# Kernel optimization log

Hardware: AMD Instinct MI355X
Metric: run time of the kernel (lower is better)

## Reference

```python
import math
import jax
import jax.numpy as jnp
from jax import lax

D_MODEL = 2048
BATCH = 4
SEQ = 8192
DEPTH = 4

GRID_W = 64
CTX_LEN = 256
N_BRANCH = 4
D_BRANCH = D_MODEL // N_BRANCH
CHUNK = 128
GMLP_GROUPS = 4
GMLP_GW = D_BRANCH // GMLP_GROUPS
CONV_W = 31
HEAD_DIM = 64
N_Q_HEADS = D_BRANCH // HEAD_DIM
N_KV_HEADS = 2
Q_PER_KV = N_Q_HEADS // N_KV_HEADS
WINDOW = 128
BLOCK = 128
ROPE_BASE = 10000.0
S5_GW = 16
S5_GROUPS = D_BRANCH // S5_GW
S5_STATE = 64
D_FF = 4 * D_MODEL
N_MOD = 6
EPS = 1e-6
NEG_INF = -1e30
COLS_A = 2 * D_BRANCH
COLS_B = 2 * D_BRANCH
COLS_Q = N_Q_HEADS * HEAD_DIM
COLS_KV = N_KV_HEADS * HEAD_DIM
COLS_D = D_BRANCH
IN_COLS = COLS_A + COLS_B + COLS_Q + 2 * COLS_KV + COLS_D


def rms_norm(x, g):
    xf = x.astype(jnp.float32)
    y = xf * lax.rsqrt(jnp.mean(xf * xf, axis=-1, keepdims=True) + EPS)
    return (y * g.astype(jnp.float32)).astype(x.dtype)


def layer_norm(x, g, b):
    xf = x.astype(jnp.float32)
    xc = xf - jnp.mean(xf, axis=-1, keepdims=True)
    var = jnp.mean(xc * xc, axis=-1, keepdims=True)
    return (xc * lax.rsqrt(var + EPS) * g.astype(jnp.float32) + b.astype(jnp.float32)).astype(x.dtype)


def rope_1d(x, pos):
    d = x.shape[-1]
    inv = ROPE_BASE ** (-jnp.arange(0, d, 2, dtype=jnp.float32) / d)
    ang = pos.astype(jnp.float32)[:, None] * inv[None, :]
    cos = jnp.cos(ang)[:, None, :]
    sin = jnp.sin(ang)[:, None, :]
    xf = x.astype(jnp.float32)
    x1, x2 = xf[..., : d // 2], xf[..., d // 2:]
    return jnp.concatenate([x1 * cos - x2 * sin, x1 * sin + x2 * cos], axis=-1).astype(x.dtype)


def axial_rope(x, row, col):
    half = HEAD_DIM // 2
    return jnp.concatenate([rope_1d(x[..., :half], row), rope_1d(x[..., half:], col)], axis=-1)


def split_in(z):
    parts = []
    start = 0
    for width in (COLS_A, COLS_B, COLS_Q, COLS_KV, COLS_KV, COLS_D):
        parts.append(z[..., start:start + width])
        start += width
    return parts


def gmlp_chunk_mix(za, ln_g, ln_b, w_s, b_s):
    za = jax.nn.gelu(za)
    u, v = jnp.split(za, 2, axis=-1)
    v = layer_norm(v, ln_g, ln_b)
    B, L, _ = v.shape
    vb = v.reshape(B, L // CHUNK, CHUNK, GMLP_GROUPS, GMLP_GW)
    mixed = jnp.einsum('gpq,bnqgc->bnpgc', w_s, vb) + b_s.T[None, None, :, :, None]
    return u * mixed.reshape(B, L, D_BRANCH)


def conformer_conv(zb, w_dw, b_dw, ln_g, ln_b):
    a, g = jnp.split(zb, 2, axis=-1)
    y = a * jax.nn.sigmoid(g)
    y = lax.conv_general_dilated(
        y, w_dw[:, None, :], window_strides=(1,), padding=[(CONV_W // 2, CONV_W // 2)],
        dimension_numbers=('NWC', 'WIO', 'NWC'), feature_group_count=D_BRANCH) + b_dw
    return jax.nn.silu(layer_norm(y, ln_g, ln_b))


def windowed_attention(q, k, v, kc, vc, sink):
    B, S = q.shape[:2]
    nb = S // BLOCK
    scale = HEAD_DIM ** -0.5
    qb = q.reshape(B, nb, BLOCK, N_KV_HEADS, Q_PER_KV, HEAD_DIM)

    def band(t):
        tp = jnp.pad(t, ((0, 0), (BLOCK, BLOCK), (0, 0), (0, 0)))
        tp = tp.reshape(B, nb + 2, BLOCK, N_KV_HEADS, HEAD_DIM)
        return jnp.concatenate([tp[:, :-2], tp[:, 1:-1], tp[:, 2:]], axis=2)

    kb, vb = band(k), band(v)
    blk = jnp.arange(nb)[:, None, None]
    qpos = blk * BLOCK + jnp.arange(BLOCK)[None, :, None]
    kpos = (blk - 1) * BLOCK + jnp.arange(3 * BLOCK)[None, None, :]
    allowed = (jnp.abs(qpos - kpos) <= WINDOW) & (kpos >= 0) & (kpos < S)
    s_loc = jnp.einsum('bnqhgd,bnkhd->bnhgqk', qb, kb, preferred_element_type=jnp.float32) * scale
    s_loc = jnp.where(allowed[None, :, None, None], s_loc, NEG_INF)
    s_ctx = jnp.einsum('bnqhgd,bchd->bnhgqc', qb, kc, preferred_element_type=jnp.float32) * scale
    sink_col = jnp.broadcast_to(sink.astype(jnp.float32).reshape(1, 1, N_KV_HEADS, Q_PER_KV, 1, 1),
                                s_loc.shape[:-1] + (1,))
    p = jax.nn.softmax(jnp.concatenate([s_loc, s_ctx, sink_col], axis=-1), axis=-1)
    n_loc = 3 * BLOCK
    n_ctx = kc.shape[1]
    p_loc = p[..., :n_loc].astype(v.dtype)
    p_ctx = p[..., n_loc:n_loc + n_ctx].astype(v.dtype)
    o = (jnp.einsum('bnhgqk,bnkhd->bnqhgd', p_loc, vb)
         + jnp.einsum('bnhgqc,bchd->bnqhgd', p_ctx, vc))
    return o.reshape(B, S, N_Q_HEADS * HEAD_DIM)


def context_attention(qc, kc, vc, sink):
    B, C = qc.shape[:2]
    scale = HEAD_DIM ** -0.5
    qg = qc.reshape(B, C, N_KV_HEADS, Q_PER_KV, HEAD_DIM)
    s = jnp.einsum('bqhgd,bkhd->bhgqk', qg, kc, preferred_element_type=jnp.float32) * scale
    sink_col = jnp.broadcast_to(sink.astype(jnp.float32).reshape(1, N_KV_HEADS, Q_PER_KV, 1, 1),
                                s.shape[:-1] + (1,))
    p = jax.nn.softmax(jnp.concatenate([s, sink_col], axis=-1), axis=-1)
    o = jnp.einsum('bhgqk,bkhd->bqhgd', p[..., :C].astype(vc.dtype), vc)
    return o.reshape(B, C, N_Q_HEADS * HEAD_DIM)


def s5_discretise(a_re, a_im, log_step, b_re, b_im):
    lam = lax.complex(a_re.astype(jnp.float32), a_im.astype(jnp.float32))
    dt = jnp.exp(log_step.astype(jnp.float32))[:, None]
    log_lbar = lam * dt
    lbar = jnp.exp(log_lbar)
    b = lax.complex(b_re.astype(jnp.float32), b_im.astype(jnp.float32))
    bbar = ((lbar - 1.0) / lam)[..., None] * b
    return log_lbar, lbar, bbar


def _ssm_combine(left, right):
    a1, b1 = left
    a2, b2 = right
    return a1 * a2, a2 * b1 + b2


def s5_scan(u, disc, s0):
    log_lbar, lbar, bbar = disc
    bu = jnp.einsum('blgc,gpc->blgp', u.astype(jnp.float32).astype(jnp.complex64), bbar)
    a = jnp.broadcast_to(lbar, bu.shape)
    _, s = lax.associative_scan(_ssm_combine, (a, bu), axis=1)
    if s0 is not None:
        steps = jnp.arange(1, u.shape[1] + 1, dtype=jnp.float32)
        s = s + jnp.exp(log_lbar[None] * steps[:, None, None])[None] * s0[:, None]
    return s


def s5_readout(u, s_f, s_b, c_re, c_im, d_skip, w_glu):
    cf = lax.complex(c_re[0].astype(jnp.float32), c_im[0].astype(jnp.float32))
    cb = lax.complex(c_re[1].astype(jnp.float32), c_im[1].astype(jnp.float32))
    y = (jnp.einsum('gcp,blgp->blgc', cf, s_f) + jnp.einsum('gcp,blgp->blgc', cb, s_b)).real
    B, L = u.shape[:2]
    y = y.reshape(B, L, D_BRANCH) + d_skip.astype(jnp.float32) * u.reshape(B, L, D_BRANCH).astype(jnp.float32)
    y = jax.nn.gelu(y).astype(u.dtype)
    a, g = jnp.split(y @ w_glu, 2, axis=-1)
    return a * jax.nn.sigmoid(g)


def merge_branches(h, branches, w_br, w_gate, b_gate, w_out):
    merged = None
    for kb, br in enumerate(branches):
        term = jax.nn.sigmoid(h @ w_gate[kb] + b_gate[kb]) * (br @ w_br[kb])
        merged = term if merged is None else merged + term
    return merged @ w_out


def sq_relu_mlp(h, w1, w2):
    return jnp.square(jax.nn.relu(h @ w1)) @ w2


def setup_inputs(seed: int = 0) -> dict:
    key = jax.random.key(seed)
    keys = jax.random.split(key, 40)

    def nrm(i, shape, s):
        return jax.random.normal(keys[i], shape, jnp.float32) * s

    L, D, G, P = DEPTH, D_MODEL, S5_GROUPS, S5_STATE
    n_idx = jnp.arange(P, dtype=jnp.float32)
    return {
        'x': nrm(0, (BATCH, SEQ, D), 1.0),
        'c': nrm(1, (BATCH, D), 1.0),
        'ctx': nrm(2, (BATCH, CTX_LEN, D), 1.0),
        'c_ctx': nrm(3, (D,), 1.0),
        'w_mod': nrm(4, (L, D, N_MOD * D), 0.5 * D ** -0.5),
        'b_mod': nrm(5, (L, N_MOD * D), 0.02),
        'norm1_g': 1.0 + nrm(6, (L, D), 0.02),
        'norm2_g': 1.0 + nrm(7, (L, D), 0.02),
        'w_in': nrm(8, (L, D, IN_COLS), D ** -0.5),
        'gmlp_ln_g': 1.0 + nrm(9, (L, D_BRANCH), 0.02),
        'gmlp_ln_b': nrm(10, (L, D_BRANCH), 0.02),
        'gmlp_ws': nrm(11, (L, GMLP_GROUPS, CHUNK, CHUNK), CHUNK ** -0.5),
        'gmlp_bs': 1.0 + nrm(12, (L, GMLP_GROUPS, CHUNK), 0.02),
        'conv_w': nrm(13, (L, CONV_W, D_BRANCH), CONV_W ** -0.5),
        'conv_b': nrm(14, (L, D_BRANCH), 0.02),
        'conv_ln_g': 1.0 + nrm(15, (L, D_BRANCH), 0.02),
        'conv_ln_b': nrm(16, (L, D_BRANCH), 0.02),
        'attn_sink': nrm(17, (L, N_Q_HEADS), 0.5),
        's5_a_re': -0.5 + nrm(18, (L, 2, G, P), 0.01),
        's5_a_im': math.pi * n_idx + nrm(19, (L, 2, G, P), 0.01),
        's5_log_step': jax.random.uniform(keys[20], (L, 2, G), jnp.float32, math.log(1e-3), math.log(1e-1)),
        's5_b_re': nrm(21, (L, G, P, S5_GW), (2 * S5_GW) ** -0.5),
        's5_b_im': nrm(22, (L, G, P, S5_GW), (2 * S5_GW) ** -0.5),
        's5_c_re': nrm(23, (L, 2, G, S5_GW, P), 0.25),
        's5_c_im': nrm(24, (L, 2, G, S5_GW, P), 0.25),
        's5_d': nrm(25, (L, D_BRANCH), 0.5),
        's5_w_glu': nrm(26, (L, D_BRANCH, 2 * D_BRANCH), D_BRANCH ** -0.5),
        'w_branch': nrm(27, (L, N_BRANCH, D_BRANCH, D), D_BRANCH ** -0.5),
        'w_gate': nrm(28, (L, N_BRANCH, D, D), D ** -0.5),
        'b_gate': nrm(29, (L, N_BRANCH, D), 0.02),
        'w_out': nrm(30, (L, D, D), D ** -0.5),
        'w_ff1': nrm(31, (L, D, D_FF), D ** -0.5),
        'w_ff2': nrm(32, (L, D_FF, D), D_FF ** -0.5),
        'final_g': 1.0 + nrm(33, (D,), 0.02),
    }


def reference(x, c, ctx, c_ctx, w_mod, b_mod, norm1_g, norm2_g, w_in,
              gmlp_ln_g, gmlp_ln_b, gmlp_ws, gmlp_bs,
              conv_w, conv_b, conv_ln_g, conv_ln_b,
              attn_sink,
              s5_a_re, s5_a_im, s5_log_step, s5_b_re, s5_b_im, s5_c_re, s5_c_im, s5_d, s5_w_glu,
              w_branch, w_gate, b_gate, w_out, w_ff1, w_ff2, final_g):
    B, S, _ = x.shape
    n_ctx = ctx.shape[1]
    rows = S // GRID_W
    row = jnp.repeat(jnp.arange(rows), GRID_W)
    col = jnp.tile(jnp.arange(GRID_W), rows)
    cond_x = jax.nn.silu(c)
    cond_c = jax.nn.silu(c_ctx)
    for l in range(DEPTH):
        mod_x = (cond_x @ w_mod[l] + b_mod[l])[:, None, :]
        mod_c = cond_c @ w_mod[l] + b_mod[l]
        shift1, scale1, gate1, shift2, scale2, gate2 = jnp.split(mod_x, N_MOD, axis=-1)
        cshift1, cscale1, cgate1, cshift2, cscale2, cgate2 = jnp.split(mod_c, N_MOD, axis=-1)
        disc_f = s5_discretise(s5_a_re[l, 0], s5_a_im[l, 0], s5_log_step[l, 0], s5_b_re[l], s5_b_im[l])
        disc_b = s5_discretise(s5_a_re[l, 1], s5_a_im[l, 1], s5_log_step[l, 1], s5_b_re[l], s5_b_im[l])

# ... rest of the reference not shown
```

## Files before the change

kernel.hip:

```cpp
#include <hip/hip_runtime.h>
#include <cstdio>
#include <cstdint>
#define USE_XCD_BAR 1


#define ECR 7

namespace pg8 {
#define PG8_LAS __attribute__((address_space(3)))
typedef unsigned short bf16_t;
typedef short bf16x8 __attribute__((ext_vector_type(8)));
typedef float f32x4 __attribute__((ext_vector_type(4)));
typedef unsigned u32x4 __attribute__((ext_vector_type(4)));
constexpr int BM = 256, BK = 64, HALF = 128, HTB = HALF * BK * 2  , STAGE_BYTES = 8 * HTB, NXCD = 8, WGM = 8;

__host__ __device__ __forceinline__ int lds_byte(int r, int c) { const int st = (r >> 4) * 2 + (c >> 5), rr = r & 15, cc = c & 31, ob = rr * 64 + cc * 2; return st * 1024 + (ob ^ (((ob >> 9) & 1) << 5)); }
__host__ __device__ __forceinline__ void stage_rc(int b, int& R, int& C) { const int st = b / 1024, sb = b % 1024, swz = sb ^ (((sb >> 9) & 1) << 5); R = (st >> 1) * 16 + swz / 64; C = (st & 1) * 32 + (swz % 64) / 2; }
__host__ __device__ __forceinline__ int perm32(int rho) { const int n = rho >> 4, i = rho & 15; return 8 * (i >> 2) + 4 * n + (i & 3); }

struct Unit { int pm, pn, kb; };
struct Gemm { const bf16_t* A; const bf16_t* Bt; int M, N, K, pad; size_t sA, sB; };

struct StaticOrder {
    int nM, nN, nwg, G, c;
// ... 354 lines not shown
}
__device__ __forceinline__ void norm_rows(const PA& a, int layer, int which, int gw, int NGW, int lane, int nrows) {
    const float* ng = a.in(which == 1 ? I_N1G : I_N2G) + layer * D;
    bf16* H = (bf16*)(a.ws() + WS_H);
    const float* mvb = (const float*)(a.ws() + WS_MOD) + (size_t)(layer * 5) * 12288 + (which == 1 ? 0 : 3) * D;
    f32x4 ca[8], cb[8]; int cur = -1;
#pragma unroll 1
    for (int r0 = gw; r0 < nrows; r0 += 3 * NGW) {
        f32x4 v[3][8]; float ss[3];
#pragma unroll
        for (int q = 0; q < 3; ++q) { const int r = r0 + q * NGW; const int rr = r < nrows ? r : r0; const f32x4* xr = (const f32x4*)xrow_src(a, layer, which, rr) + lane; ss[q] = 0.f;
#pragma unroll
            for (int j = 0; j < 8; ++j) v[q][j] = xr[64 * j]; }
#pragma unroll
        for (int q = 0; q < 3; ++q) {
#pragma unroll
            for (int j = 0; j < 8; ++j) ss[q] += (v[q][j].x * v[q][j].x + v[q][j].y * v[q][j].y) + (v[q][j].z * v[q][j].z + v[q][j].w * v[q][j].w); }
#pragma unroll
        for (int q = 0; q < 3; ++q) ss[q] = wave_sum(ss[q]);
#pragma unroll
        for (int q = 0; q < 3; ++q) { const int r = r0 + q * NGW; if (r < nrows) {
            const float rs = 1.f / sqrtf(ss[q] * (1.f / D) + EPS);
            const int s = r < NLAT ? (r >> 13) : 4;
            if (s != cur) { cur = s; const float* mv = mvb + (size_t)s * 12288;
#pragma unroll
                for (int j = 0; j < 8; ++j) { const int col = (lane + 64 * j) * 4; ca[j] = *(const f32x4*)(ng + col) * (*(const f32x4*)(mv + D + col) + 1.f); cb[j] = *(const f32x4*)(mv + col); } }
            u32x2* o8 = (u32x2*)(H + (size_t)r * D) + lane;
#pragma unroll
            for (int j = 0; j < 8; ++j) { const f32x4 y = (v[q][j] * rs) * ca[j] + cb[j]; o8[64 * j] = (u32x2){pk2(y.x, y.y), pk2(y.z, y.w)}; } } }
    }
}

__device__ __forceinline__ void norm_ctx_rows(const PA& a, int layer, int gw, int NGW, int lane) {
    const float* ng = a.in(I_N1G) + layer * D; bf16* H = (bf16*)(a.ws() + WS_H);
    const float* mv = (const float*)(a.ws() + WS_MOD) + (size_t)(layer * 5 + 4) * 12288;
    const float* g2 = (const float*)(a.ws() + WS_MOD) + (size_t)((layer - 1) * 5 + 4) * 12288 + 5 * D;
    const float* part = (const float*)(a.ws() + WS_PART);
    for (int rc = gw; rc < NCTX; rc += NGW) {
        f32x4* xr = (f32x4*)(a.ws() + WS_XC + (size_t)rc * D * 4) + lane; f32x4 v[8]; float ss = 0.f;
#pragma unroll
        for (int j = 0; j < 8; ++j) { const int col = (lane + 64 * j) * 4; const float* pp = part + (size_t)rc * D + col;
            const f32x4 p = ((*(const f32x4*)pp + *(const f32x4*)(pp + (size_t)NCTX * D)) + *(const f32x4*)(pp + (size_t)2 * NCTX * D)) + *(const f32x4*)(pp + (size_t)3 * NCTX * D);
            v[j] = xr[64 * j] + *(const f32x4*)(g2 + col) * p; xr[64 * j] = v[j];
            ss += (v[j].x * v[j].x + v[j].y * v[j].y) + (v[j].z * v[j].z + v[j].w * v[j].w); }
        const float sm = wave_sum(ss); if (lane == 0) ((float*)(a.ws() + WS_RS1))[NLAT + rc] = 1.f / sqrtf(sm * (1.f / D) + EPS);
        u32x2* o8 = (u32x2*)(H + (size_t)(NLAT + rc) * D) + lane;
#pragma unroll
        for (int j = 0; j < 8; ++j) { const int col = (lane + 64 * j) * 4;
            const f32x4 y = v[j] * *(const f32x4*)(ng + col) * (*(const f32x4*)(mv + D + col) + 1.f);
            o8[64 * j] = (u32x2){pk2(y.x, y.y), pk2(y.z, y.w)}; }
    }
}

__device__ __forceinline__ void merge_ctx_rows(const PA& a, int gw, int NGW, int lane) {
    const float* part = (const float*)(a.ws() + WS_PART); bf16* MGp = (bf16*)(a.ws() + WS_MG);
    for (int rc = gw; rc < NCTX; rc += NGW) {
        u32x2* o8 = (u32x2*)(MGp + (size_t)(NLAT + rc) * D) + lane; f32x4 v[8];
#pragma unroll
        for (int j = 0; j < 8; ++j) { const int col = (lane + 64 * j) * 4; const float* pp = part + (size_t)rc * D + col;
            v[j] = ((*(const f32x4*)pp + *(const f32x4*)(pp + (size_t)NCTX * D)) + *(const f32x4*)(pp + (size_t)2 * NCTX * D)) + *(const f32x4*)(pp + (size_t)3 * NCTX * D); }
#pragma unroll
        for (int j = 0; j < 8; ++j) o8[64 * j] = (u32x2){pk2(v[j].x, v[j].y), pk2(v[j].z, v[j].w)};
    }
}
__device__ __forceinline__ void outproj_ctx_rows(const PA& a, int layer, int gw, int NGW, int lane) {
    const float* ng = a.in(I_N2G) + layer * D; bf16* H = (bf16*)(a.ws() + WS_H);
    const float* mv = (const float*)(a.ws() + WS_MOD) + (size_t)(layer * 5 + 4) * 12288;
    const float* part = (const float*)(a.ws() + WS_PART);
    const float* srcb = layer == 0 ? a.in(I_CTX) : (const float*)(a.ws() + WS_XC);
    for (int rc = gw; rc < NCTX; rc += NGW) {
        const f32x4* xs = (const f32x4*)(srcb + (size_t)rc * D) + lane; f32x4* xr = (f32x4*)(a.ws() + WS_XC + (size_t)rc * D * 4) + lane; f32x4 v[8]; float ss = 0.f;
#pragma unroll
        for (int j = 0; j < 8; ++j) { const int col = (lane + 64 * j) * 4; const float* pp = part + (size_t)rc * D + col;
            const f32x4 p = ((*(const f32x4*)pp + *(const f32x4*)(pp + (size_t)NCTX * D)) + *(const f32x4*)(pp + (size_t)2 * NCTX * D)) + *(const f32x4*)(pp + (size_t)3 * NCTX * D);
            v[j] = xs[64 * j] + *(const f32x4*)(mv + 2 * D + col) * p; }
#pragma unroll
        for (int j = 0; j < 8; ++j) { xr[64 * j] = v[j]; ss += (v[j].x * v[j].x + v[j].y * v[j].y) + (v[j].z * v[j].z + v[j].w * v[j].w); }
        const float sm = wave_sum(ss); if (lane == 0) ((float*)(a.ws() + WS_RS2))[NLAT + rc] = 1.f / sqrtf(sm * (1.f / D) + EPS);
        u32x2* o8 = (u32x2*)(H + (size_t)(NLAT + rc) * D) + lane;
#pragma unroll
        for (int j = 0; j < 8; ++j) { const int col = (lane + 64 * j) * 4;
            const f32x4 y = v[j] * *(const f32x4*)(ng + col) * (*(const f32x4*)(mv + 4 * D + col) + 1.f);
            o8[64 * j] = (u32x2){pk2(y.x, y.y), pk2(y.z, y.w)}; }
    }
}

__device__ __forceinline__ void final_rows(const PA& a, int gw, int NGW, int lane) {
    const float* fg = a.in(I_FINALG);
#pragma unroll 1
    for (int r0 = gw; r0 < NLAT; r0 += 2 * NGW) {
        f32x4 v[2][8]; float ss[2];
#pragma unroll
        for (int q = 0; q < 2; ++q) { const int r = r0 + q * NGW; const int rr = r < NLAT ? r : r0; const f32x4* xr = (const f32x4*)(a.out() + (size_t)rr * D) + lane; ss[q] = 0.f;
#pragma unroll
            for (int j = 0; j < 8; ++j) v[q][j] = xr[64 * j]; }
#pragma unroll
        for (int q = 0; q < 2; ++q) {
#pragma unroll
            for (int j = 0; j < 8; ++j) ss[q] += (v[q][j].x * v[q][j].x + v[q][j].y * v[q][j].y) + (v[q][j].z * v[q][j].z + v[q][j].w * v[q][j].w); }
#pragma unroll
        for (int q = 0; q < 2; ++q) ss[q] = wave_sum(ss[q]);
#pragma unroll
        for (int q = 0; q < 2; ++q) { const int r = r0 + q * NGW; if (r < NLAT) { const float rs = 1.f / sqrtf(ss[q] * (1.f / D) + EPS); f32x4* xw = (f32x4*)(a.out() + (size_t)r * D) + lane;
#pragma unroll
            for (int j = 0; j < 8; ++j) { const int col = (lane + 64 * j) * 4; xw[64 * j] = v[q][j] * rs * *(const f32x4*)(fg + col); } } }
    }
}

__device__ __forceinline__ void rs2_rows(const PA& a, int gtid, int nthr, int nrows, size_t rs_off = WS_RS2) {
    const f32x4* ps = (const f32x4*)(a.ws() + WS_PS); float* rs = (float*)(a.ws() + rs_off);
    for (int r = gtid; r < nrows; r += nthr) { float s = 0.f;
#pragma unroll
        for (int j = 0; j < 8; ++j) { const f32x4 p = ps[(size_t)r * 8 + j]; s += (p.x + p.y) + (p.z + p.w); }
        rs[r] = 1.f / sqrtf(s * (1.f / D) + EPS); }
}
__device__ __forceinline__ void shw_rows(const PA& a, int l, int shidx, const bf16* W, int N, float* out, const float* bias, LAS unsigned char* lds, int tid, int gw, int NGW) {
    LAS float* sh = (LAS float*)lds; const int lane = tid & 63;
// ... 102 lines not shown
    __device__ __forceinline__ void operator()(const f32x4 (&acc)[2][2][4][2], const Unit& un, int wr, int wc, int fr, int fq) const {
        const int rbase = un.pm * 256 + wr * 64 + fr, cw = un.pn * 256 + wc * 32 + 8 * fq;
        f32x4 b0[2], b1[2];
#pragma unroll
        for (int bj = 0; bj < 2; ++bj) { b0[bj] = ACT == 0 ? *(const f32x4*)(bias + cw + bj * 128) : (f32x4){0.f, 0.f, 0.f, 0.f}; b1[bj] = ACT == 0 ? *(const f32x4*)(bias + cw + bj * 128 + 4) : (f32x4){0.f, 0.f, 0.f, 0.f}; }
        EPI_LOOP { const int row = rbase + ai * 128 + m * 16, col = cw + bj * 128; f32x4 v0 = acc[ai][bj][m][0], v1 = acc[ai][bj][m][1];
            if (ACT == 0) { v0 += b0[bj]; v1 += b1[bj];
                v0 = (f32x4){sigmoidf_(v0.x), sigmoidf_(v0.y), sigmoidf_(v0.z), sigmoidf_(v0.w)}; v1 = (f32x4){sigmoidf_(v1.x), sigmoidf_(v1.y), sigmoidf_(v1.z), sigmoidf_(v1.w)}; }
            else { v0 = __builtin_elementwise_max(v0, (f32x4){0.f, 0.f, 0.f, 0.f}); v1 = __builtin_elementwise_max(v1, (f32x4){0.f, 0.f, 0.f, 0.f}); v0 = v0 * v0; v1 = v1 * v1; }
            u32x4 w; w.x = pk2(v0.x, v0.y); w.y = pk2(v0.z, v0.w); w.z = pk2(v1.x, v1.y); w.w = pk2(v1.z, v1.w);
            *(u32x4*)(o + (size_t)row * ldc + col) = w; }
    }
};
struct EpiGate {
    static constexpr bool PERM = true, AFTER_DRAIN = false;
    bf16* o; const float* rs; const float* shw;
    __device__ __forceinline__ void operator()(const f32x4 (&acc)[2][2][4][2], const Unit& un, int wr, int wc, int fr, int fq) const {
        const int rbase = un.pm * 256 + wr * 64 + fr, cw = un.pn * 256 + wc * 32 + 8 * fq;
        const int slot = un.pm < (NLAT / 256) ? (un.pm >> 5) : 4; const float* sw = shw + (size_t)slot * DFF;
        f32x4 s0[2], s1[2]; float rr[2][4];
#pragma unroll
        for (int bj = 0; bj < 2; ++bj) { s0[bj] = *(const f32x4*)(sw + cw + bj * 128); s1[bj] = *(const f32x4*)(sw + cw + bj * 128 + 4); }
#pragma unroll
        for (int ai = 0; ai < 2; ++ai)
#pragma unroll
            for (int m = 0; m < 4; ++m) rr[ai][m] = rs[rbase + ai * 128 + m * 16];
        EPI_LOOP { const int row = rbase + ai * 128 + m * 16, col = cw + bj * 128; const float r = rr[ai][m];
            f32x4 v0 = acc[ai][bj][m][0] * r + s0[bj], v1 = acc[ai][bj][m][1] * r + s1[bj];
            v0 = (f32x4){sigmoidf_(v0.x), sigmoidf_(v0.y), sigmoidf_(v0.z), sigmoidf_(v0.w)}; v1 = (f32x4){sigmoidf_(v1.x), sigmoidf_(v1.y), sigmoidf_(v1.z), sigmoidf_(v1.w)};
            u32x4 w; w.x = pk2(v0.x, v0.y); w.y = pk2(v0.z, v0.w); w.z = pk2(v1.x, v1.y); w.w = pk2(v1.z, v1.w);
            *(u32x4*)(o + (size_t)row * DFF + col) = w; }
    }
};
struct EpiMerge {
    static constexpr bool PERM = true, AFTER_DRAIN = false;
    const bf16* gate; bf16* mg;
    __device__ __forceinline__ void operator()(const f32x4 (&acc)[2][2][4][2], const Unit& un, int wr, int wc, int fr, int fq) const {
        const int rbase = un.pm * 256 + wr * 64 + fr, cw = un.pn * 256 + wc * 32 + 8 * fq, kb = un.kb;
#pragma unroll
        for (int ai = 0; ai < 2; ++ai) {
            u32x4 ga_[4][2], pa_[4][2];
#pragma unroll
            for (int m = 0; m < 4; ++m)
#pragma unroll
                for (int bj = 0; bj < 2; ++bj) { const int row = rbase + ai * 128 + m * 16, col = cw + bj * 128; ga_[m][bj] = *(const u32x4*)(gate + (size_t)row * DFF + kb * D + col);
                    pa_[m][bj] = kb > 0 ? *(const u32x4*)(mg + (size_t)row * D + col) : (u32x4){0u, 0u, 0u, 0u}; }
#pragma unroll
            for (int m = 0; m < 4; ++m)
#pragma unroll
                for (int bj = 0; bj < 2; ++bj) { const int row = rbase + ai * 128 + m * 16, col = cw + bj * 128; const f32x4 v0 = acc[ai][bj][m][0], v1 = acc[ai][bj][m][1]; const u32x4 gw = ga_[m][bj], pm = pa_[m][bj];
                    const f32x4 r0 = (f32x4){bflo(gw.x) * v0.x, bfhi(gw.x) * v0.y, bflo(gw.y) * v0.z, bfhi(gw.y) * v0.w} + (f32x4){bflo(pm.x), bfhi(pm.x), bflo(pm.y), bfhi(pm.y)};
                    const f32x4 r1 = (f32x4){bflo(gw.z) * v1.x, bfhi(gw.z) * v1.y, bflo(gw.w) * v1.z, bfhi(gw.w) * v1.w} + (f32x4){bflo(pm.z), bfhi(pm.z), bflo(pm.w), bfhi(pm.w)};
                    u32x4 w; w.x = pk2(r0.x, r0.y); w.y = pk2(r0.z, r0.w); w.z = pk2(r1.x, r1.y); w.w = pk2(r1.z, r1.w); *(u32x4*)(mg + (size_t)row * D + col) = w; } }
    }
};
struct EpiMergePart {
    static constexpr bool PERM = true, AFTER_DRAIN = false;
    const bf16* gate; float* part;
    __device__ __forceinline__ void operator()(const f32x4 (&acc)[2][2][4][2], const Unit& un, int wr, int wc, int fr, int fq) const {
        const int rbase = un.pm * 256 + wr * 64 + fr, cw = un.pn * 256 + wc * 32 + 8 * fq, kb = un.kb;
        float* pb = part + (size_t)kb * NCTX * D;
#pragma unroll
        for (int ai = 0; ai < 2; ++ai) {
            u32x4 ga_[4][2];
#pragma unroll
            for (int m = 0; m < 4; ++m)
#pragma unroll
                for (int bj = 0; bj < 2; ++bj) ga_[m][bj] = *(const u32x4*)(gate + (size_t)(rbase + ai * 128 + m * 16) * DFF + kb * D + cw + bj * 128);
#pragma unroll
            for (int m = 0; m < 4; ++m)
#pragma unroll
                for (int bj = 0; bj < 2; ++bj) { const int row = rbase + ai * 128 + m * 16 - NLAT, col = cw + bj * 128; const f32x4 v0 = acc[ai][bj][m][0], v1 = acc[ai][bj][m][1]; const u32x4 gw = ga_[m][bj];
                    float* dp = pb + (size_t)row * D + col;
                    *(f32x4*)dp = (f32x4){bflo(gw.x) * v0.x, bfhi(gw.x) * v0.y, bflo(gw.y) * v0.z, bfhi(gw.y) * v0.w};
                    *(f32x4*)(dp + 4) = (f32x4){bflo(gw.z) * v1.x, bfhi(gw.z) * v1.y, bflo(gw.w) * v1.z, bfhi(gw.w) * v1.w}; } }
    }
};
struct EpiResidN {
    static constexpr bool PERM = true, AFTER_DRAIN = false;
    const float *srcl, *srcc; float *dstl, *dstc; const float* modg; bf16* xg; const float* ng2; const float* sc2; float* ps;
    __device__ __forceinline__ void operator()(const f32x4 (&acc)[2][2][4][2], const Unit& un, int wr, int wc, int fr_, int fq_) const {
        const int ln_ = lane_fresh(), fr = ln_ & 15, fq = ln_ >> 4; (void)fr_; (void)fq_;
        const int rbase = un.pm * 256 + wr * 64 + fr, cw = un.pn * 256 + wc * 32 + 8 * fq;
        const bool lat = un.pm < (NLAT / 256);
        const int slot = lat ? (un.pm >> 5) : 4;
        const float* src = lat ? srcl : srcc; float* dst = lat ? dstl : dstc; const int radj = lat ? 0 : NLAT;
        const float* gp = modg + (size_t)slot * 12288; const float* sp2 = sc2 + (size_t)slot * 12288;
        float ssq[2][4];
#pragma unroll
        for (int ai = 0; ai < 2; ++ai)
#pragma unroll
            for (int m = 0; m < 4; ++m) ssq[ai][m] = 0.f;
        f32x4 g0[2], g1[2], y0s[2], y1s[2];
#pragma unroll
        for (int bj = 0; bj < 2; ++bj) { const int col = cw + bj * 128; g0[bj] = *(const f32x4*)(gp + col); g1[bj] = *(const f32x4*)(gp + col + 4);
            y0s[bj] = *(const f32x4*)(ng2 + col) * (*(const f32x4*)(sp2 + col) + 1.f); y1s[bj] = *(const f32x4*)(ng2 + col + 4) * (*(const f32x4*)(sp2 + col + 4) + 1.f); }
#pragma unroll
        for (int ai = 0; ai < 2; ++ai) {
            f32x4 xa[4][2][2];
#pragma unroll
            for (int m = 0; m < 4; ++m)
#pragma unroll
                for (int bj = 0; bj < 2; ++bj) { const float* sp = src + (size_t)(rbase + ai * 128 + m * 16 - radj) * D + cw + bj * 128; xa[m][bj][0] = *(const f32x4*)sp; xa[m][bj][1] = *(const f32x4*)(sp + 4); }
#pragma unroll
            for (int m = 0; m < 4; ++m)
#pragma unroll
                for (int bj = 0; bj < 2; ++bj) { const int row = rbase + ai * 128 + m * 16, col = cw + bj * 128; const f32x4 v0 = acc[ai][bj][m][0], v1 = acc[ai][bj][m][1];
                    float* dp = dst + (size_t)(row - radj) * D + col;
                    const f32x4 x0 = xa[m][bj][0] + g0[bj] * v0, x1 = xa[m][bj][1] + g1[bj] * v1;
                    *(f32x4*)dp = x0; *(f32x4*)(dp + 4) = x1;
                    ssq[ai][m] += (x0.x * x0.x + x0.y * x0.y) + (x0.z * x0.z + x0.w * x0.w) + (x1.x * x1.x + x1.y * x1.y) + (x1.z * x1.z + x1.w * x1.w);
                    const f32x4 y0 = x0 * y0s[bj], y1 = x1 * y1s[bj];
                    u32x4 w; w.x = pk2(y0.x, y0.y); w.y = pk2(y0.z, y0.w); w.z = pk2(y1.x, y1.y); w.w = pk2(y1.z, y1.w); *(u32x4*)(xg + (size_t)row * D + col) = w; } }
#pragma unroll
        for (int ai = 0; ai < 2; ++ai)
#pragma unroll
            for (int m = 0; m < 4; ++m) { float s = ssq[ai][m]; s += shx<16>(s); s += shx<32>(s);
                if (fq == 0) ps[((size_t)(rbase + ai * 128 + m * 16) * 8 + un.pn) * 4 + wc] = s; }
    }
};
struct EpiFfn1 {
    static constexpr bool PERM = true, AFTER_DRAIN = false;
    bf16* o; const float* rs; const float* shw;
    __device__ __forceinline__ void operator()(const f32x4 (&acc)[2][2][4][2], const Unit& un, int wr, int wc, int fr, int fq) const {
        const int rbase = un.pm * 256 + wr * 64 + fr, cw = un.pn * 256 + wc * 32 + 8 * fq;
        const int slot = un.pm < (NLAT / 256) ? (un.pm >> 5) : 4; const float* sw = shw + (size_t)slot * DFF;
        f32x4 s0[2], s1[2]; float rr[2][4];
#pragma unroll
// ... 477 lines not shown
#endif
#ifndef REP_B
#define REP_B 1
#endif
#ifndef REP_C
#define REP_C 1
#endif
#ifndef REP_C2
#define REP_C2 1
#endif
#ifndef REP_D
#define REP_D 1
#endif
#ifndef REP_E
#define REP_E 1
#endif
#ifndef REP_F
#define REP_F 1
#endif
#ifndef REP_H
#define REP_H 1
#endif
#ifndef REP_I
#define REP_I 1
#endif

__global__ void __launch_bounds__(512, 2) mega_fwd(Args args) {
    extern __shared__ __attribute__((aligned(16))) unsigned char lds[];
    LAS unsigned char* ldsL = (LAS unsigned char*)lds;
    const int Ggemm = (int)gridDim.x, Gthin = Ggemm < THIN_GRID ? Ggemm : THIN_GRID;
    const int bid0 = blockIdx.x, G0 = gridDim.x, wave_s = __builtin_amdgcn_readfirstlane((int)threadIdx.x >> 6);
    volatile LAS unsigned* MISC = (volatile LAS unsigned*)(ldsL + MISC_OFF);
    PA a; a.tab = MISC + 64;
#ifdef USE_XCD_BAR
    if (threadIdx.x < 64) MISC[threadIdx.x] = 0u;
#endif
    if (threadIdx.x == 64) {
#pragma unroll
        for (int i = 0; i < 34; ++i) { const unsigned long long v = (unsigned long long)args.in[i]; a.tab[2 * i] = (unsigned)v; a.tab[2 * i + 1] = (unsigned)(v >> 32); }
        { const unsigned long long v = (unsigned long long)args.out; a.tab[68] = (unsigned)v; a.tab[69] = (unsigned)(v >> 32); }
        { const unsigned long long v = (unsigned long long)args.ws; a.tab[70] = (unsigned)v; a.tab[71] = (unsigned)(v >> 32); }
    }
    __syncthreads();
#ifdef USE_XCD_BAR
    { XcdBarrier bar0 = xcd_barrier_post((unsigned*)(a.ws() + WS_CTL) + CW_BAR, MISC + 8); (void)bar0; }
#endif

    RUN(1, Ggemm, { PH_BEGIN prologue_block(a, bid, ldsL, tid); if (bid >= 193 && bid < 193 + 32) s5disc_thread(a, (bid - 193) * 512 + tid); __syncthreads(); }
        { PH_BEGIN convert_layer(a, 0, (LAS float*)ldsL + wave * 32 * 65, gw, NGW, lane, bid * 512 + tid, G * 512); } )
    for (int l = 0; l < DEPTH; ++l) {
        const int Mrows = (l == DEPTH - 1) ? NLAT : NTOK;
        const int cb_ = (Ggemm - GRID_C >= 32) ? GRID_C : 0;
        const int eC = ECR * (Ggemm - GRID_C), eC2 = eC, eD = eC2 + 1 * (Ggemm - GRID_D);
        RUN(1, (l == 0 ? Ggemm : Gthin),
            if (l == 0) {
            { PH_BEGIN for (int u = bid; u < 32; u += G) s5_tables_unit(a, l, u, ldsL, tid); }
            { PH_BEGIN norm_rows(a, l, 1, gw, NGW, lane, NTOK); neutral_norm1(a, bid * 512 + tid, G * 512); } }
            else {
            { PH_BEGIN rs2_rows(a, bid * 512 + tid, G * 512, NLAT, WS_RS1); norm_ctx_rows(a, l, gw, NGW, lane); }
            { PH_BEGIN shw_rows(a, l, 0, WSP(const bf16, WS_WIN), INC, WSP(float, WS_SHWIN), nullptr, ldsL, tid, gw, NGW); }
            { PH_BEGIN shw_rows(a, l, 0, WSP(const bf16, WS_WG), DFF, WSP(float, WS_SHWG), a.in(I_BGATE) + (size_t)l * 4 * D, ldsL, tid, gw, NGW); } } )
        RUN(REP_B, Ggemm,
            { PH_BEGIN EpiInProj E; E.ga = WSP(bf16, WS_GA); E.yb = WSP(bf16, WS_YB); E.q = WSP(bf16, WS_Q); E.k = WSP(bf16, WS_K); E.vT = WSP(bf16, WS_VT); E.vcT = WSP(bf16, WS_VCT); E.u = WSP(bf16, WS_U);
              E.rope = WSP(const f32x2, WS_ROPE); E.rs = WSP(const float, WS_RS1); E.shw = WSP(const float, WS_SHWIN); GEMM_PHASE(EpiInProj, WSP(const bf16, WS_H), WSP(const bf16, WS_WIN), NTOK, INC, D, E); } )
        RUN2(REP_C, GRID_C,
#ifdef CARRY_IN_C
            { PH_BEGIN unsigned n_ = 0u; for (int u = G - 1 - bid; u < 352; u += G) { s5_state_unit(a, u, ldsL, tid); ++n_; }
              asm volatile("s_waitcnt vmcnt(0)" ::: "memory"); __syncthreads();
              if (tid == 0) { __builtin_amdgcn_fence(__ATOMIC_RELEASE, "agent"); asm volatile("s_waitcnt vmcnt(0)" ::: "memory");
                              xb_add((unsigned*)(ws + WS_CTL) + CW_S5CNT + 64 * l, n_); } }
            { PH_BEGIN for (int u = G - 1 - bid; u < NTOK / 128; u += G) gmlp_unit(a, l, u, ldsL, tid); }
            { PH_BEGIN for (int u = bid; u < NTOK / 32; u += G) conv_unit(a, l, u, ldsL, tid); }
            { PH_BEGIN for (int u = bid; u < 1024 + 32; u += G) attn_unit(a, l, u, ldsL, tid); }
            { PH_BEGIN shw_rows(a, l, 3, WSP(const bf16, WS_WF1), DFF, WSP(float, WS_SHW), nullptr, ldsL, tid, gw, NGW); }
            { PH_BEGIN if (cb_ == 0 && bid < 32) { CARRY_BLOCK(bid) } },
#else
            { PH_BEGIN for (int r_ = 0; r_ < REP_GMLP; ++r_) for (int u = G - 1 - bid; u < NTOK / 128; u += G) gmlp_unit(a, l, u, ldsL, tid); }
            { PH_BEGIN for (int r_ = 0; r_ < REP_CONV; ++r_) for (int u = bid; u < NTOK / 32; u += G) conv_unit(a, l, u, ldsL, tid); }
            { PH_BEGIN for (int r_ = 0; r_ < REP_ATTN; ++r_) for (int u = bid; u < 1024 + 32; u += G) attn_unit(a, l, u, ldsL, tid); }
            { PH_BEGIN for (int r_ = 0; r_ < REP_S5S; ++r_) for (int u = G - 1 - bid; u < 352; u += G) s5_state_unit(a, u, ldsL, tid); }
            { PH_BEGIN shw_rows(a, l, 3, WSP(const bf16, WS_WF1), DFF, WSP(float, WS_SHW), nullptr, ldsL, tid, gw, NGW); },
#endif
#ifdef CARRY_IN_C
            GATES_EARLY(0, eC) { PH_BEGIN if (cb_ != 0 && bid - cb_ < 32) { CARRY_BLOCK(bid - cb_) } } )
#else
            GATES_EARLY(0, eC) )
#endif
#ifndef CARRY_IN_C
        RUN2(REP_C2, GRID_C2, { PH_BEGIN if ((wave & 3) == 0) for (int s = bid * 2 + (wave >> 2); s < 256; s += G * 2) s5_carry_seq(a, s, lane); }, GATES_EARLY(eC, eC2) )
#endif
        RUN2(REP_D, GRID_D, { PH_BEGIN for (int u = bid; u < 352; u += G) s5_out_unit(a, u, ldsL, tid); __syncthreads(); }, GATES_EARLY(eC2, eD) )
        RUN(REP_E, Ggemm,
            { PH_BEGIN EpiGlu E; E.o = WSP(bf16, WS_BR) + (size_t)3 * NTOK * 512; GEMM_PHASE(EpiGlu, WSP(const bf16, WS_YG), WSP(const bf16, WS_WGLU), Mrows, 1024, DB, E); }
            { PH_BEGIN EpiGate E; E.o = WSP(bf16, WS_G); E.rs = WSP(const float, WS_RS1); E.shw = WSP(const float, WS_SHWG);
              pg8::Gemm g_{}; g_.A = WSP(const bf16, WS_H); g_.Bt = WSP(const bf16, WS_WG); g_.M = Mrows; g_.N = DFF; g_.K = D; g_.pad = 0; g_.sA = 0; g_.sB = 0;
              pg8::RangeOrder S_; S_.init(Mrows, DFF, eD, 1 << 30, G, (bid + (G >> 1)) % G);
              pg8::gemm_phase<EpiGate, pg8::RangeOrder, true, true>(ldsL, g_, S_, E, tid); } )
        RUN(REP_F, Ggemm,
            { PH_BEGIN EpiMerge E; E.gate = WSP(const bf16, WS_G); E.mg = WSP(bf16, WS_MG);
              pg8::Gemm g_{}; g_.A = WSP(const bf16, WS_BR); g_.Bt = WSP(const bf16, WS_WBR); g_.M = NLAT; g_.N = D; g_.K = DB; g_.pad = 0; g_.sA = (size_t)NTOK * 512 * 2; g_.sB = (size_t)D * DB * 2;
              pg8::QuadOrder S_; S_.init(NLAT, D, G, bid); pg8::gemm_phase<EpiMerge, pg8::QuadOrder, true, true>(ldsL, g_, S_, E, tid); }
            if (l + 1 < DEPTH) {
            { PH_BEGIN EpiMergePart E; E.gate = WSP(const bf16, WS_G); E.part = WSP(float, WS_PART);
              pg8::Gemm g_{}; g_.A = WSP(const bf16, WS_BR); g_.Bt = WSP(const bf16, WS_WBR); g_.M = NTOK; g_.N = D; g_.K = DB; g_.pad = 0; g_.sA = (size_t)NTOK * 512 * 2; g_.sB = (size_t)D * DB * 2;
              pg8::SliceOrder S_; S_.init(NLAT / 256, NCTX / 256, D / 256, 128, bid >= G - 128 ? bid - (G - 128) : -1); pg8::gemm_phase<EpiMergePart, pg8::SliceOrder, true, true>(ldsL, g_, S_, E, tid); } } )
        if (l + 1 < DEPTH) { RUN(1, Gthin, { PH_BEGIN merge_ctx_rows(a, gw, NGW, lane); } ) }
        RUN(1, Ggemm,
            { PH_BEGIN EpiResidN E; E.srcl = l == 0 ? a.in(I_X) : (const float*)a.out(); E.srcc = l == 0 ? a.in(I_CTX) : WSP(const float, WS_XC); E.dstl = a.out(); E.dstc = WSP(float, WS_XC);
              E.modg = WSP(const float, WS_MOD) + (size_t)l * 5 * 12288 + 2 * D; E.xg = WSP(bf16, WS_H); E.ng2 = a.in(I_N2G) + l * D; E.sc2 = WSP(const float, WS_MOD) + (size_t)l * 5 * 12288 + 4 * D; E.ps = WSP(float, WS_PS);
              GEMM_PHASE(EpiResidN, WSP(const bf16, WS_MG), WSP(const bf16, WS_WOUT), NLAT, D, D, E); }
            if (l + 1 < DEPTH) {
            { PH_BEGIN EpiPart E; E.part = WSP(float, WS_PART);
              pg8::Gemm g_{}; g_.A = WSP(const bf16, WS_MG); g_.Bt = WSP(const bf16, WS_WOUT); g_.M = NTOK; g_.N = D; g_.K = D / 4; g_.pad = D; g_.sA = (size_t)(D / 4) * 2; g_.sB = (size_t)(D / 4) * 2;
              pg8::SliceOrder S_; S_.init(NLAT / 256, NCTX / 256, D / 256, 128, bid < 128 ? bid : -1); pg8::gemm_phase<EpiPart, pg8::SliceOrder, true, true>(ldsL, g_, S_, E, tid); } } )
        RUN(REP_H, Gthin, { PH_BEGIN rs2_rows(a, bid * 512 + tid, G * 512, NLAT); if (l + 1 < DEPTH) outproj_ctx_rows(a, l, gw, NGW, lane); } )
        RUN(REP_I, Ggemm,
            { PH_BEGIN EpiFfn1 E; E.o = WSP(bf16, WS_G); E.rs = WSP(const float, WS_RS2); E.shw = WSP(const float, WS_SHW); GEMM_PHASE(EpiFfn1, WSP(const bf16, WS_H), WSP(const bf16, WS_WF1), Mrows, DFF, D, E); } )
        RUN(1, Ggemm,
            if (l + 1 < DEPTH) {
            { PH_BEGIN EpiResidN E; E.srcl = a.out(); E.srcc = WSP(const float, WS_XC); E.dstl = a.out(); E.dstc = WSP(float, WS_XC); E.modg = WSP(const float, WS_MOD) + (size_t)l * 5 * 12288 + 5 * D;
              E.xg = WSP(bf16, WS_H); E.ng2 = a.in(I_N1G) + (l + 1) * D; E.sc2 = WSP(const float, WS_MOD) + (size_t)(l + 1) * 5 * 12288 + 1 * D; E.ps = WSP(float, WS_PS);
              GEMM_PHASE(EpiResidN, WSP(const bf16, WS_G), WSP(const bf16, (l & 1) ? WS_WF2B : WS_WF2), NLAT, D, DFF, E); } }
            else {
            { PH_BEGIN EpiResid E; E.srcl = a.out(); E.srcc = WSP(const float, WS_XC); E.dstl = a.out(); E.dstc = WSP(float, WS_XC); E.modg = WSP(const float, WS_MOD) + (size_t)l * 5 * 12288 + 5 * D;
              GEMM_PHASE(EpiResid, WSP(const bf16, WS_G), WSP(const bf16, (l & 1) ? WS_WF2B : WS_WF2), NLAT, D, DFF, E); } }
            if (l + 1 < DEPTH) {
            { PH_BEGIN EpiPart E; E.part = WSP(float, WS_PART);
              pg8::Gemm g_{}; g_.A = WSP(const bf16, WS_G); g_.Bt = WSP(const bf16, (l & 1) ? WS_WF2B : WS_WF2); g_.M = NTOK; g_.N = D; g_.K = DFF / 4; g_.pad = DFF; g_.sA = (size_t)(DFF / 4) * 2; g_.sB = (size_t)(DFF / 4) * 2;
              pg8::SliceOrder S_; S_.init(NLAT / 256, NCTX / 256, D / 256, 128, bid < 128 ? bid : -1); pg8::gemm_phase<EpiPart, pg8::SliceOrder, true, true>(ldsL, g_, S_, E, tid); }
            { PH_BEGIN constexpr int ISPLIT = 23000;
              if (bid >= 128 && bid < G - 32) convert_layer(a, l + 1, (LAS float*)ldsL + wave * 32 * 65, (bid - 128) * 8 + wave, (G - 160) * 8, lane, (bid - 128) * 512 + tid, (G - 160) * 512, 0, ISPLIT);
              else if (bid < 128) convert_layer(a, l + 1, (LAS float*)ldsL + wave * 32 * 65, bid * 8 + wave, 128 * 8, lane, bid * 512 + tid, 128 * 512, ISPLIT, 1 << 30); }
            { PH_BEGIN if (bid >= G - 32) s5_tables_unit(a, l + 1, bid - (G - 32), ldsL, tid); } } )
    }
    { const int Gsel = Ggemm; PH_BEGIN final_rows(a, gw, NGW, lane); }
}

extern "C" void kernel_launch(void* const* d_in, const int* in_sizes, int n_in, void* d_out, int out_size, void* d_ws, size_t ws_size, hipStream_t stream) {
    static int grid = 0;
    if (grid == 0) {
        if (n_in != 34 || ws_size < WS_TOTAL) { fprintf(stderr, "kernel_launch: unexpected n_in %d or ws_size %zu (< %zu)\n", n_in, ws_size, (size_t)WS_TOTAL); grid = -1; return; }
        int dev = 0, cus = 0, per_cu = 0;
        if (hipGetDevice(&dev) != hipSuccess || hipDeviceGetAttribute(&cus, hipDeviceAttributeMultiprocessorCount, dev) != hipSuccess) { grid = -1; return; }
        if (hipFuncSetAttribute((const void*)mega_fwd, hipFuncAttributeMaxDynamicSharedMemorySize, LDS_BYTES) != hipSuccess) { fprintf(stderr, "kernel_launch: hipFuncSetAttribute failed\n"); grid = -1; return; }
        if (hipOccupancyMaxActiveBlocksPerMultiprocessor(&per_cu, (const void*)mega_fwd, 512, LDS_BYTES) != hipSuccess || per_cu < 1) { fprintf(stderr, "kernel_launch: occupancy query says %d\n", per_cu); }
        (void)hipGetLastError();
        grid = cus;
        if (grid < 225) { fprintf(stderr, "kernel_launch: %d CUs: the prologue needs >= 225 workgroups\n", grid); grid = -1; return; }
    }
    if (grid < 0) return;
#ifdef USE_XCD_BAR
    (void)hipMemsetAsync((char*)d_ws + WS_CTL, 0, CTL_ZERO_BYTES, stream);
#endif
    Args a{}; for (int i = 0; i < 34; ++i) a.in[i] = (const float*)d_in[i]; a.out = (float*)d_out; a.ws = (unsigned char*)d_ws; a.layer = 0; a.which = 0;
    hipLaunchKernelGGL(mega_fwd, dim3(grid), dim3(512), LDS_BYTES, stream, a);
}
```

Baseline: 18.54 ms.

## Fold context rows into the merge GEMM and drop split-K partial merge phase

The branch-merge GEMM now covers all token rows (latent and context) in one QuadOrder pass. This replaces the separate split-K partial-sum GEMM for context rows and the thin reduction phase that summed those partials into the merge buffer. It removes one phase and its grid-wide barrier, plus the fp32 partial traffic. In exchange the context rows are processed with the full-K tiling on the same grid. Several thin phases also now launch with the full GEMM grid size instead of the thin grid.

```diff
diff --git a/kernel.hip b/kernel.hip
--- a/kernel.hip
+++ b/kernel.hip
@@ -430,17 +430,6 @@
     }
 }
 
-__device__ __forceinline__ void merge_ctx_rows(const PA& a, int gw, int NGW, int lane) {
-    const float* part = (const float*)(a.ws() + WS_PART); bf16* MGp = (bf16*)(a.ws() + WS_MG);
-    for (int rc = gw; rc < NCTX; rc += NGW) {
-        u32x2* o8 = (u32x2*)(MGp + (size_t)(NLAT + rc) * D) + lane; f32x4 v[8];
-#pragma unroll
-        for (int j = 0; j < 8; ++j) { const int col = (lane + 64 * j) * 4; const float* pp = part + (size_t)rc * D + col;
-            v[j] = ((*(const f32x4*)pp + *(const f32x4*)(pp + (size_t)NCTX * D)) + *(const f32x4*)(pp + (size_t)2 * NCTX * D)) + *(const f32x4*)(pp + (size_t)3 * NCTX * D); }
-#pragma unroll
-        for (int j = 0; j < 8; ++j) o8[64 * j] = (u32x2){pk2(v[j].x, v[j].y), pk2(v[j].z, v[j].w)};
-    }
-}
 __device__ __forceinline__ void outproj_ctx_rows(const PA& a, int layer, int gw, int NGW, int lane) {
     const float* ng = a.in(I_N2G) + layer * D; bf16* H = (bf16*)(a.ws() + WS_H);
     const float* mv = (const float*)(a.ws() + WS_MOD) + (size_t)(layer * 5 + 4) * 12288;
@@ -649,28 +638,6 @@
                     const f32x4 r0 = (f32x4){bflo(gw.x) * v0.x, bfhi(gw.x) * v0.y, bflo(gw.y) * v0.z, bfhi(gw.y) * v0.w} + (f32x4){bflo(pm.x), bfhi(pm.x), bflo(pm.y), bfhi(pm.y)};
                     const f32x4 r1 = (f32x4){bflo(gw.z) * v1.x, bfhi(gw.z) * v1.y, bflo(gw.w) * v1.z, bfhi(gw.w) * v1.w} + (f32x4){bflo(pm.z), bfhi(pm.z), bflo(pm.w), bfhi(pm.w)};
                     u32x4 w; w.x = pk2(r0.x, r0.y); w.y = pk2(r0.z, r0.w); w.z = pk2(r1.x, r1.y); w.w = pk2(r1.z, r1.w); *(u32x4*)(mg + (size_t)row * D + col) = w; } }
-    }
-};
-struct EpiMergePart {
-    static constexpr bool PERM = true, AFTER_DRAIN = false;
-    const bf16* gate; float* part;
-    __device__ __forceinline__ void operator()(const f32x4 (&acc)[2][2][4][2], const Unit& un, int wr, int wc, int fr, int fq) const {
-        const int rbase = un.pm * 256 + wr * 64 + fr, cw = un.pn * 256 + wc * 32 + 8 * fq, kb = un.kb;
-        float* pb = part + (size_t)kb * NCTX * D;
-#pragma unroll
-        for (int ai = 0; ai < 2; ++ai) {
-            u32x4 ga_[4][2];
-#pragma unroll
-            for (int m = 0; m < 4; ++m)
-#pragma unroll
-                for (int bj = 0; bj < 2; ++bj) ga_[m][bj] = *(const u32x4*)(gate + (size_t)(rbase + ai * 128 + m * 16) * DFF + kb * D + cw + bj * 128);
-#pragma unroll
-            for (int m = 0; m < 4; ++m)
-#pragma unroll
-                for (int bj = 0; bj < 2; ++bj) { const int row = rbase + ai * 128 + m * 16 - NLAT, col = cw + bj * 128; const f32x4 v0 = acc[ai][bj][m][0], v1 = acc[ai][bj][m][1]; const u32x4 gw = ga_[m][bj];
-                    float* dp = pb + (size_t)row * D + col;
-                    *(f32x4*)dp = (f32x4){bflo(gw.x) * v0.x, bfhi(gw.x) * v0.y, bflo(gw.y) * v0.z, bfhi(gw.y) * v0.w};
-                    *(f32x4*)(dp + 4) = (f32x4){bflo(gw.z) * v1.x, bfhi(gw.z) * v1.y, bflo(gw.w) * v1.z, bfhi(gw.w) * v1.w}; } }
     }
 };
 struct EpiResidN {
@@ -1254,7 +1221,7 @@
         const int Mrows = (l == DEPTH - 1) ? NLAT : NTOK;
         const int cb_ = (Ggemm - GRID_C >= 32) ? GRID_C : 0;
         const int eC = ECR * (Ggemm - GRID_C), eC2 = eC, eD = eC2 + 1 * (Ggemm - GRID_D);
-        RUN(1, (l == 0 ? Ggemm : Gthin),
+        RUN(1, Ggemm,
             if (l == 0) {
             { PH_BEGIN for (int u = bid; u < 32; u += G) s5_tables_unit(a, l, u, ldsL, tid); }
             { PH_BEGIN norm_rows(a, l, 1, gw, NGW, lane, NTOK); neutral_norm1(a, bid * 512 + tid, G * 512); } }
@@ -1300,13 +1267,8 @@
               pg8::gemm_phase<EpiGate, pg8::RangeOrder, true, true>(ldsL, g_, S_, E, tid); } )
         RUN(REP_F, Ggemm,
             { PH_BEGIN EpiMerge E; E.gate = WSP(const bf16, WS_G); E.mg = WSP(bf16, WS_MG);
-              pg8::Gemm g_{}; g_.A = WSP(const bf16, WS_BR); g_.Bt = WSP(const bf16, WS_WBR); g_.M = NLAT; g_.N = D; g_.K = DB; g_.pad = 0; g_.sA = (size_t)NTOK * 512 * 2; g_.sB = (size_t)D * DB * 2;
-              pg8::QuadOrder S_; S_.init(NLAT, D, G, bid); pg8::gemm_phase<EpiMerge, pg8::QuadOrder, true, true>(ldsL, g_, S_, E, tid); }
-            if (l + 1 < DEPTH) {
-            { PH_BEGIN EpiMergePart E; E.gate = WSP(const bf16, WS_G); E.part = WSP(float, WS_PART);
-              pg8::Gemm g_{}; g_.A = WSP(const bf16, WS_BR); g_.Bt = WSP(const bf16, WS_WBR); g_.M = NTOK; g_.N = D; g_.K = DB; g_.pad = 0; g_.sA = (size_t)NTOK * 512 * 2; g_.sB = (size_t)D * DB * 2;
-              pg8::SliceOrder S_; S_.init(NLAT / 256, NCTX / 256, D / 256, 128, bid >= G - 128 ? bid - (G - 128) : -1); pg8::gemm_phase<EpiMergePart, pg8::SliceOrder, true, true>(ldsL, g_, S_, E, tid); } } )
-        if (l + 1 < DEPTH) { RUN(1, Gthin, { PH_BEGIN merge_ctx_rows(a, gw, NGW, lane); } ) }
+              pg8::Gemm g_{}; g_.A = WSP(const bf16, WS_BR); g_.Bt = WSP(const bf16, WS_WBR); g_.M = Mrows; g_.N = D; g_.K = DB; g_.pad = 0; g_.sA = (size_t)NTOK * 512 * 2; g_.sB = (size_t)D * DB * 2;
+              pg8::QuadOrder S_; S_.init(Mrows, D, G, bid); pg8::gemm_phase<EpiMerge, pg8::QuadOrder, true, true>(ldsL, g_, S_, E, tid); } )
         RUN(1, Ggemm,
             { PH_BEGIN EpiResidN E; E.srcl = l == 0 ? a.in(I_X) : (const float*)a.out(); E.srcc = l == 0 ? a.in(I_CTX) : WSP(const float, WS_XC); E.dstl = a.out(); E.dstc = WSP(float, WS_XC);
               E.modg = WSP(const float, WS_MOD) + (size_t)l * 5 * 12288 + 2 * D; E.xg = WSP(bf16, WS_H); E.ng2 = a.in(I_N2G) + l * D; E.sc2 = WSP(const float, WS_MOD) + (size_t)l * 5 * 12288 + 4 * D; E.ps = WSP(float, WS_PS);
@@ -1315,7 +1277,7 @@
             { PH_BEGIN EpiPart E; E.part = WSP(float, WS_PART);
               pg8::Gemm g_{}; g_.A = WSP(const bf16, WS_MG); g_.Bt = WSP(const bf16, WS_WOUT); g_.M = NTOK; g_.N = D; g_.K = D / 4; g_.pad = D; g_.sA = (size_t)(D / 4) * 2; g_.sB = (size_t)(D / 4) * 2;
               pg8::SliceOrder S_; S_.init(NLAT / 256, NCTX / 256, D / 256, 128, bid < 128 ? bid : -1); pg8::gemm_phase<EpiPart, pg8::SliceOrder, true, true>(ldsL, g_, S_, E, tid); } } )
-        RUN(REP_H, Gthin, { PH_BEGIN rs2_rows(a, bid * 512 + tid, G * 512, NLAT); if (l + 1 < DEPTH) outproj_ctx_rows(a, l, gw, NGW, lane); } )
+        RUN(REP_H, Ggemm, { PH_BEGIN rs2_rows(a, bid * 512 + tid, G * 512, NLAT); if (l + 1 < DEPTH) outproj_ctx_rows(a, l, gw, NGW, lane); } )
         RUN(REP_I, Ggemm,
             { PH_BEGIN EpiFfn1 E; E.o = WSP(bf16, WS_G); E.rs = WSP(const float, WS_RS2); E.shw = WSP(const float, WS_SHW); GEMM_PHASE(EpiFfn1, WSP(const bf16, WS_H), WSP(const bf16, WS_WF1), Mrows, DFF, D, E); } )
         RUN(1, Ggemm,
```

Measured after the change: 18.52 ms. No clear change (-0.1%).
